# Kernel optimization log

Measured on AMD Instinct MI355X. Metric: run time of the kernel, lower is better.

## Reference

```python
"""Hybrid bidirectional encoder trunk: DEPTH layers of parallel head-group token mixing (MLA + multi-scale pooling + chunked spatial gating) and a SwiGLU FFN.

Inputs:
  x          (BATCH, SEQ, D_MODEL) float32 residual stream
  positions  (BATCH, SEQ) int32 token positions (used by the decoupled rotary key/query)
  per-layer parameters stacked on a leading DEPTH axis, plus a final RMSNorm gain.
Output: (BATCH, SEQ, D_MODEL) float32.
"""
import jax, jax.numpy as jnp
from jax import lax

D_MODEL = 1024
BATCH = 4
SEQ = 8192
DEPTH = 2

MLA_HEADS = 8
QK_NOPE_DIM = 64
QK_ROPE_DIM = 32
V_HEAD_DIM = 64
Q_LORA_RANK = 384
KV_LORA_RANK = 256
ROPE_THETA = 10000.0
Q_BLOCK = 128
MLA_WIDTH = MLA_HEADS * V_HEAD_DIM
POOL_WINDOWS = (2, 4, 8, 16)
POOL_GROUP_DIM = 64
POOL_WIDTH = len(POOL_WINDOWS) * POOL_GROUP_DIM
SG_HEADS = 4
SG_HEAD_DIM = 64
SG_WIDTH = SG_HEADS * SG_HEAD_DIM
SG_CHUNK = 128
D_MIX = MLA_WIDTH + POOL_WIDTH + SG_WIDTH
IN_COLS = Q_LORA_RANK + KV_LORA_RANK + QK_ROPE_DIM + POOL_WIDTH + 2 * SG_WIDTH
D_FF = -(-(8 * D_MODEL) // (3 * 256)) * 256
EPS = 1e-6


def rmsnorm(x, g):
    xf = x.astype(jnp.float32)
    y = xf * lax.rsqrt(jnp.mean(xf * xf, axis=-1, keepdims=True) + EPS)
    return (y * g.astype(jnp.float32)).astype(x.dtype)


def rope_tables(positions):
    inv_freq = ROPE_THETA ** (-jnp.arange(0, QK_ROPE_DIM, 2, dtype=jnp.float32) / QK_ROPE_DIM)
    ang = positions.astype(jnp.float32)[..., None] * inv_freq
    return jnp.cos(ang), jnp.sin(ang)


def apply_rope(t, cos, sin):
    tf = t.astype(jnp.float32)
    half = QK_ROPE_DIM // 2
    t1, t2 = tf[..., :half], tf[..., half:]
    out = jnp.concatenate([t1 * cos - t2 * sin, t1 * sin + t2 * cos], axis=-1)
    return out.astype(t.dtype)


def mla_mixer(h_q, h_kv, k_rope_in, positions, q_norm_g, kv_norm_g, w_uq, w_ukv):
    B, S, _ = h_q.shape
    cq = rmsnorm(h_q, q_norm_g)
    q = jnp.einsum('bsr,rn->bsn', cq, w_uq).reshape(B, S, MLA_HEADS, QK_NOPE_DIM + QK_ROPE_DIM)
    q_nope, q_rope = q[..., :QK_NOPE_DIM], q[..., QK_NOPE_DIM:]
    ckv = rmsnorm(h_kv, kv_norm_g)
    kv = jnp.einsum('bsr,rn->bsn', ckv, w_ukv).reshape(B, S, MLA_HEADS, QK_NOPE_DIM + V_HEAD_DIM)
    k_nope, v = kv[..., :QK_NOPE_DIM], kv[..., QK_NOPE_DIM:]
    cos, sin = rope_tables(positions)
    q_rope = apply_rope(q_rope, cos[:, :, None, :], sin[:, :, None, :])
    k_rope = apply_rope(k_rope_in, cos, sin)
    scale = (QK_NOPE_DIM + QK_ROPE_DIM) ** -0.5
    nb = S // Q_BLOCK

    def blockify(t):
        return jnp.moveaxis(t.reshape(B, nb, Q_BLOCK, *t.shape[2:]), 1, 0)

    def attend(blk):
        qn, qr = blk
        s = (jnp.einsum('bqhd,bkhd->bhqk', qn, k_nope)
             + jnp.einsum('bqhr,bkr->bhqk', qr, k_rope))
        p = jax.nn.softmax(s.astype(jnp.float32) * scale, axis=-1).astype(v.dtype)
        return jnp.einsum('bhqk,bkhd->bqhd', p, v)

    o = lax.map(attend, (blockify(q_nope), blockify(q_rope)))
    return jnp.moveaxis(o, 0, 1).reshape(B, S, MLA_WIDTH)


def pool_mixer(h, w_pool, pool_scale):
    B, S, _ = h.shape
    hf = h.astype(jnp.float32)
    cs = jnp.concatenate([jnp.zeros((B, 1, POOL_WIDTH), jnp.float32), lax.cumsum(hf, axis=1)], axis=1)
    t = jnp.arange(S)
    outs = []
    for g, w in enumerate(POOL_WINDOWS):
        left = w // 2
        right = w - 1 - left
        lo = jnp.clip(t - left, 0, S)
        hi = jnp.clip(t + right + 1, 0, S)
        sl = slice(g * POOL_GROUP_DIM, (g + 1) * POOL_GROUP_DIM)
        csg = cs[:, :, sl]
        mean = (csg[:, hi] - csg[:, lo]) / (hi - lo).astype(jnp.float32)[None, :, None]
        d = (mean - hf[:, :, sl]).astype(h.dtype)
        outs.append(jnp.einsum('bsc,cd->bsd', d, w_pool[g]))
    return jnp.concatenate(outs, axis=-1) * pool_scale


def sg_mixer(h_uv, sg_norm_g, w_s, b_s):
    B, S, _ = h_uv.shape
    z = jax.nn.gelu(h_uv)
    u, v = z[..., :SG_WIDTH], z[..., SG_WIDTH:]
    v = rmsnorm(v.reshape(B, S, SG_HEADS, SG_HEAD_DIM), sg_norm_g.reshape(SG_HEADS, SG_HEAD_DIM))
    vc = v.reshape(B, S // SG_CHUNK, SG_CHUNK, SG_HEADS, SG_HEAD_DIM)
    mixed = jnp.einsum('gpq,bcqgd->bcpgd', w_s, vc) + b_s.T[None, None, :, :, None]
    return u * mixed.reshape(B, S, SG_WIDTH)


def setup_inputs(seed: int = 0) -> dict:
    key = jax.random.key(seed)
    ks = jax.random.split(key, 20)
    f32 = jnp.float32

    def nrm(k, shape, fan_in):
        return jax.random.normal(k, shape, f32) * (fan_in ** -0.5)

    def gain(k, shape):
        return 1.0 + 0.05 * jax.random.normal(k, shape, f32)

    x = jax.random.normal(ks[0], (BATCH, SEQ, D_MODEL), f32)
    positions = jnp.broadcast_to(jnp.arange(SEQ, dtype=jnp.int32), (BATCH, SEQ))
    return {
        "x": x,
        "positions": positions,
        "mix_norm": gain(ks[1], (DEPTH, D_MODEL)),
        "w_in": nrm(ks[2], (DEPTH, D_MODEL, IN_COLS), D_MODEL),
        "q_norm": gain(ks[3], (DEPTH, Q_LORA_RANK)),
        "kv_norm": gain(ks[4], (DEPTH, KV_LORA_RANK)),
        "w_uq": nrm(ks[5], (DEPTH, Q_LORA_RANK, MLA_HEADS * (QK_NOPE_DIM + QK_ROPE_DIM)), Q_LORA_RANK),
        "w_ukv": nrm(ks[6], (DEPTH, KV_LORA_RANK, MLA_HEADS * (QK_NOPE_DIM + V_HEAD_DIM)), KV_LORA_RANK),
        "w_pool": nrm(ks[7], (DEPTH, len(POOL_WINDOWS), POOL_GROUP_DIM, POOL_GROUP_DIM), POOL_GROUP_DIM),
        "pool_scale": gain(ks[8], (DEPTH, POOL_WIDTH)),
        "sg_norm": gain(ks[9], (DEPTH, SG_WIDTH)),
        "w_s": nrm(ks[10], (DEPTH, SG_HEADS, SG_CHUNK, SG_CHUNK), SG_CHUNK),
        "b_s": 1.0 + 0.05 * jax.random.normal(ks[11], (DEPTH, SG_HEADS, SG_CHUNK), f32),
        "w_o": nrm(ks[12], (DEPTH, D_MIX, D_MODEL), D_MIX),
        "ffn_norm": gain(ks[13], (DEPTH, D_MODEL)),
        "w_gate": nrm(ks[14], (DEPTH, D_MODEL, D_FF), D_MODEL),
        "w_up": nrm(ks[15], (DEPTH, D_MODEL, D_FF), D_MODEL),
        "w_down": nrm(ks[16], (DEPTH, D_FF, D_MODEL), D_FF),
        "final_norm": gain(ks[17], (D_MODEL,)),
    }


def reference(x, positions, mix_norm, w_in, q_norm, kv_norm, w_uq, w_ukv, w_pool, pool_scale,
              sg_norm, w_s, b_s, w_o, ffn_norm, w_gate, w_up, w_down, final_norm):
    o1 = Q_LORA_RANK
    o2 = o1 + KV_LORA_RANK
    o3 = o2 + QK_ROPE_DIM
    o4 = o3 + POOL_WIDTH
    for l in range(DEPTH):
        h = rmsnorm(x, mix_norm[l])
        p = jnp.einsum('bsd,dn->bsn', h, w_in[l])
        a = mla_mixer(p[..., :o1], p[..., o1:o2], p[..., o2:o3], positions,
                      q_norm[l], kv_norm[l], w_uq[l], w_ukv[l])
        b = pool_mixer(p[..., o3:o4], w_pool[l], pool_scale[l])
        c = sg_mixer(p[..., o4:], sg_norm[l], w_s[l], b_s[l])
        mix = jnp.concatenate([a, b, c], axis=-1)
        x = x + jnp.einsum('bsn,nd->bsd', mix, w_o[l])
        h = rmsnorm(x, ffn_norm[l])
        g = jnp.einsum('bsd,df->bsf', h, w_gate[l])
        u = jnp.einsum('bsd,df->bsf', h, w_up[l])
        x = x + jnp.einsum('bsf,fd->bsd', jax.nn.silu(g) * u, w_down[l])
    return rmsnorm(x, final_norm)
```

## Files before the change

kernel.hip:

```cpp
#include <hip/hip_runtime.h>
#include <hip/hip_cooperative_groups.h>
#include <cstdio>
#include <cstdint>
namespace cg = cooperative_groups;

#ifndef MK_MULTI
#define MK_MULTI 0
#endif

namespace pg8 {
#define PG8_LAS __attribute__((address_space(3)))
typedef unsigned short bf16_t;
typedef short bf16x8 __attribute__((ext_vector_type(8)));
typedef float f32x4 __attribute__((ext_vector_type(4)));
typedef unsigned u32x4 __attribute__((ext_vector_type(4)));
constexpr int BM = 256, BK = 64, HALF = 128, HTB = HALF * BK * 2  , STAGE_BYTES = 8 * HTB, NXCD = 8, WGM = 8;

__host__ __device__ __forceinline__ int lds_byte(int r, int c) { const int st = (r >> 4) * 2 + (c >> 5), rr = r & 15, cc = c & 31, ob = rr * 64 + cc * 2; return st * 1024 + (ob ^ (((ob >> 9) & 1) << 5)); }
__host__ __device__ __forceinline__ void stage_rc(int b, int& R, int& C) { const int st = b / 1024, sb = b % 1024, swz = sb ^ (((sb >> 9) & 1) << 5); R = (st >> 1) * 16 + swz / 64; C = (st & 1) * 32 + (swz % 64) / 2; }
__host__ __device__ __forceinline__ int perm32(int rho) { const int n = rho >> 4, i = rho & 15; return 8 * (i >> 2) + 4 * n + (i & 3); }

struct Unit { int pm, pn; };
struct Gemm { const bf16_t* A; const bf16_t* Bt; int M, N, K; };

// ... 27 lines not shown
                const float sc = __builtin_amdgcn_rsqf(rss[row] * (1.f / 1024.f) + 1e-6f);
#pragma unroll
                for (int bj = 0; bj < 2; ++bj) *(u32x4*)(rowp + bj * HALF) = pack8(acc[ai][bj][m][0] * sc, acc[ai][bj][m][1] * sc); asm volatile("" ::: "memory"); }
    }
};
struct EpiQ {
    static constexpr bool PERM = true, AFTER_DRAIN = false;
    bf16_t* Q; const float* rope; float c2;
    __device__ __forceinline__ void operator()(const f32x4 (&acc)[2][2][4][2], const Unit& u, int wr, int wc, int fr_, int fq_) const {
        int fr = fr_, fq = fq_; asm volatile("" : "+v"(fr), "+v"(fq));
        const int row0 = u.pm * BM + wr * 64 + fr;
#pragma unroll
        for (int bj = 0; bj < 2; ++bj) {
            const int col = u.pn * BM + bj * HALF + wc * 32 + 8 * fq; const int h = col / 96, j = col - h * 96;
#pragma unroll
            for (int ai = 0; ai < 2; ++ai)
#pragma unroll
                for (int m = 0; m < 4; ++m) {
                    const int row = row0 + ai * HALF + m * 16; const int b = row >> 13, s = row & (SEQ_ - 1);
                    f32x4 v0 = acc[ai][bj][m][0], v1 = acc[ai][bj][m][1];
                    if (j >= 64) {
                        const f32x4* cs = (const f32x4*)(rope + ((size_t)row * 16 + ((j - 64) >> 1)) * 2);
                        const f32x4 c01 = cs[0], c23 = cs[1];
                        f32x4 w0, w1;
                        w0[0] = v0[0] * c01[0] - v0[1] * c01[1]; w0[1] = v0[0] * c01[1] + v0[1] * c01[0];
                        w0[2] = v0[2] * c01[2] - v0[3] * c01[3]; w0[3] = v0[2] * c01[3] + v0[3] * c01[2];
                        w1[0] = v1[0] * c23[0] - v1[1] * c23[1]; w1[1] = v1[0] * c23[1] + v1[1] * c23[0];
                        w1[2] = v1[2] * c23[2] - v1[3] * c23[3]; w1[3] = v1[2] * c23[3] + v1[3] * c23[2];
                        v0 = w0; v1 = w1;
                    }
                    v0 = v0 * c2; v1 = v1 * c2;
                    *(u32x4*)(Q + ((size_t)(b * NH_ + h) * SEQ_ + s) * 96 + j) = pack8(v0, v1); asm volatile("" ::: "memory");
                }
        }
    }
};
struct EpiKV {
    static constexpr bool PERM = true, AFTER_DRAIN = false;
    bf16_t* Kb; bf16_t* Vb;
    __device__ __forceinline__ void operator()(const f32x4 (&acc)[2][2][4][2], const Unit& u, int wr, int wc, int fr_, int fq_) const {
        int fr = fr_, fq = fq_; asm volatile("" : "+v"(fr), "+v"(fq));
        const int row0 = u.pm * BM + wr * 64 + fr;
#pragma unroll
        for (int bj = 0; bj < 2; ++bj) {
            const int col = u.pn * BM + bj * HALF + wc * 32 + 8 * fq; const int h = col >> 7, j = col & 127;
#pragma unroll
            for (int ai = 0; ai < 2; ++ai)
#pragma unroll
                for (int m = 0; m < 4; ++m) {
                    const int row = row0 + ai * HALF + m * 16; const int b = row >> 13, s = row & (SEQ_ - 1);
                    const size_t tok = (size_t)(b * NH_ + h) * SEQ_ + s;
                    bf16_t* dst = (j < 64) ? (Kb + tok * 96 + j) : (Vb + tok * 64 + (j - 64));
                    *(u32x4*)dst = pack8(acc[ai][bj][m][0], acc[ai][bj][m][1]); asm volatile("" ::: "memory");
                }
        }
    }
};
template <bool RESB, bool OUTF, bool STATS> struct EpiRes {
    static constexpr bool PERM = true, AFTER_DRAIN = false;
    const float* res; float* out; int ldc; bf16_t* xb; float* rss;
    __device__ __forceinline__ void operator()(const f32x4 (&acc)[2][2][4][2], const Unit& u, int wr, int wc, int fr_, int fq_) const {
        int fr = fr_, fq = fq_; asm volatile("" : "+v"(fr), "+v"(fq));
        const int row0 = u.pm * BM + wr * 64 + fr, col0 = u.pn * BM + wc * 32 + 8 * fq, lane = fq * 16 + fr;
#pragma unroll
        for (int ai = 0; ai < 2; ++ai)
#pragma unroll
            for (int m = 0; m < 4; ++m) { const int row = row0 + ai * HALF + m * 16; const size_t off = (size_t)row * ldc + col0; float ss = 0.f;
#pragma unroll
                for (int bj = 0; bj < 2; ++bj) {
                    f32x4 r0, r1;
                    if (RESB) { const u32x4 w = *(const u32x4*)(xb + off + bj * HALF);
                        r0[0] = __builtin_bit_cast(float, w.x << 16); r0[1] = __builtin_bit_cast(float, w.x & 0xffff0000u); r0[2] = __builtin_bit_cast(float, w.y << 16); r0[3] = __builtin_bit_cast(float, w.y & 0xffff0000u);
                        r1[0] = __builtin_bit_cast(float, w.z << 16); r1[1] = __builtin_bit_cast(float, w.z & 0xffff0000u); r1[2] = __builtin_bit_cast(float, w.w << 16); r1[3] = __builtin_bit_cast(float, w.w & 0xffff0000u); }
                    else { r0 = *(const f32x4*)(res + off + bj * HALF); r1 = *(const f32x4*)(res + off + bj * HALF + 4); }
                    const f32x4 y0 = r0 + acc[ai][bj][m][0], y1 = r1 + acc[ai][bj][m][1];
                    if (OUTF) { *(f32x4*)(out + off + bj * HALF) = y0; *(f32x4*)(out + off + bj * HALF + 4) = y1; }
                    else *(u32x4*)(xb + off + bj * HALF) = pack8(y0, y1);
                    if (STATS) ss += (y0[0] * y0[0] + y0[1] * y0[1]) + (y0[2] * y0[2] + y0[3] * y0[3]) + (y1[0] * y1[0] + y1[1] * y1[1]) + (y1[2] * y1[2] + y1[3] * y1[3]); }
                if (STATS) {
                    ss += __builtin_bit_cast(float, __builtin_amdgcn_ds_bpermute((lane ^ 16) << 2, __builtin_bit_cast(int, ss)));
                    ss += __builtin_bit_cast(float, __builtin_amdgcn_ds_bpermute((lane ^ 32) << 2, __builtin_bit_cast(int, ss)));
                    if (fq == 0) atomicAdd(rss + row, ss);
                }
                asm volatile("" ::: "memory"); }
    }
};
struct EpiGU {
    static constexpr bool PERM = true, AFTER_DRAIN = false;
    bf16_t* O; int ldc; const float* rss;
    __device__ __forceinline__ void operator()(const f32x4 (&acc)[2][2][4][2], const Unit& u, int wr, int wc, int fr_, int fq_) const {
        int fr = fr_, fq = fq_; asm volatile("" : "+v"(fr), "+v"(fq));
        const int row0 = u.pm * BM + wr * 64 + fr, col0 = u.pn * HALF + wc * 32 + 8 * fq;
#pragma unroll
        for (int ai = 0; ai < 2; ++ai)
#pragma unroll
            for (int m = 0; m < 4; ++m) { const int row = row0 + ai * HALF + m * 16;
                const float sc = __builtin_amdgcn_rsqf(rss[row] * (1.f / 1024.f) + 1e-6f);
                f32x4 o[2];
#pragma unroll
                for (int n = 0; n < 2; ++n)
#pragma unroll
                    for (int j = 0; j < 4; ++j) { const float g = acc[ai][0][m][n][j] * sc, up = acc[ai][1][m][n][j] * sc;
                        o[n][j] = g * __builtin_amdgcn_rcpf(1.f + __builtin_amdgcn_exp2f(-1.4426950408889634f * g)) * up; }
                *(u32x4*)(O + (size_t)row * ldc + col0) = pack8(o[0], o[1]); asm volatile("" ::: "memory");
            }
    }
};

template <class Epi, class Sched, bool ALIGN_EPI = false, bool SP2 = false>
__device__ __forceinline__ void gemm_phase(PG8_LAS unsigned char* lds, const Gemm g, const Sched& S, const Epi& E, const int tid) {
    const int wid = __builtin_amdgcn_readfirstlane(tid >> 6), lane = tid & 63, wr = wid >> 2, wc = wid & 3, fr = lane & 15, fq = lane >> 4;
    const int K = g.K, nt = K / BK;
    unsigned voffA[2], voffB[2];
#pragma unroll
    for (int i = 0; i < 2; ++i) { int R, C; stage_rc(tid * 16 + i * 8192, R, C); const int Rb = Epi::PERM ? ((R & ~31) + perm32(R & 31)) : R;
        voffA[i] = (unsigned)(R * K + C) * 2u; voffB[i] = (unsigned)(Rb * K + C) * 2u; }
    const size_t kstep = (size_t)(BK * 2);
    const size_t hstep = (size_t)HALF * K * 2;
    const size_t tstep = 2 * hstep;
    const unsigned ldsw = (unsigned)wid * 1024u;
    const int aoff = lds_byte(wr * 64 + fr, fq * 8), boff = lds_byte(wc * 32 + fr, fq * 8);
#define PG8_SA(b, h) (((b) * 2 + (h)) * HTB)
#define PG8_SB(b, h) ((4 + (b) * 2 + (h)) * HTB)
#define PG8_STAGE(bufoff, gbase, voff) do { _Pragma("unroll") for (int _i = 0; _i < 2; ++_i) \
        __builtin_amdgcn_global_load_lds((const unsigned*)((const char*)(gbase) + (voff)[_i]), (PG8_LAS unsigned*)(lds + (bufoff) + ldsw + _i * 8192), 16, 0, 0); } while (0)
#define PG8_LDA(dst, b, h) do { _Pragma("unroll") for (int m = 0; m < 4; ++m) _Pragma("unroll") for (int k = 0; k < 2; ++k) dst[m][k] = *(const PG8_LAS bf16x8*)(lds + PG8_SA(b, h) + aoff + m * 2048 + k * 1024); } while (0)
#define PG8_LDB(dst, b, h) do { _Pragma("unroll") for (int n = 0; n < 2; ++n) _Pragma("unroll") for (int k = 0; k < 2; ++k) dst[n][k] = *(const PG8_LAS bf16x8*)(lds + PG8_SB(b, h) + boff + n * 2048 + k * 1024); } while (0)
#define PG8_MMA(ai, bj, At, Bt) do { __builtin_amdgcn_s_setprio(1); _Pragma("unroll") for (int m = 0; m < 4; ++m) _Pragma("unroll") for (int n = 0; n < 2; ++n) _Pragma("unroll") for (int k = 0; k < 2; ++k) \
        acc[ai][bj][m][n] = __builtin_amdgcn_mfma_f32_16x16x32_bf16(Bt[n][k], At[m][k], acc[ai][bj][m][n], 0, 0, 0); __builtin_amdgcn_s_setprio(0); } while (0)
#define PG8_WAIT_V(n) asm volatile("s_waitcnt vmcnt(" #n ")" ::: "memory")
#define PG8_WAIT_L(n) asm volatile("s_waitcnt lgkmcnt(" #n ")" ::: "memory")
#define PG8_BAR __builtin_amdgcn_s_barrier()
#define PG8_SCHED __builtin_amdgcn_sched_barrier(0)
    Unit cur, nxt; int ui = 0;
    if (!S.next(0, cur)) return;
    f32x4 acc[2][2][4][2];
#pragma unroll
    for (int a = 0; a < 2; ++a)
#pragma unroll
        for (int b = 0; b < 2; ++b)
#pragma unroll
            for (int m = 0; m < 4; ++m)
#pragma unroll
                for (int n = 0; n < 2; ++n) acc[a][b][m][n] = (f32x4){0.f, 0.f, 0.f, 0.f};
    bf16x8 At[4][2], B0[2][2], B1[2][2];
    const char* cA = (const char*)g.A + (size_t)cur.pm * tstep; const char* cB = (const char*)g.Bt + (size_t)cur.pn * tstep;
    S.a_ready(cur);
    if constexpr (SP2) {
        PG8_STAGE(PG8_SB(0, 0), cB, voffB); PG8_STAGE(PG8_SB(0, 1), cB + hstep, voffB); PG8_STAGE(PG8_SA(0, 0), cA, voffA); PG8_STAGE(PG8_SA(0, 1), cA + hstep, voffA);
        if (wr == 1) PG8_BAR;
        PG8_WAIT_V(2); PG8_BAR;
        PG8_STAGE(PG8_SB(1, 0), cB + kstep, voffB); PG8_STAGE(PG8_SA(1, 0), cA + kstep, voffA); PG8_STAGE(PG8_SB(1, 1), cB + hstep + kstep, voffB);
        PG8_WAIT_V(6); PG8_BAR;
    } else {
        PG8_STAGE(PG8_SB(0, 0), cB, voffB); PG8_STAGE(PG8_SA(0, 0), cA, voffA); PG8_STAGE(PG8_SB(0, 1), cB + hstep, voffB); PG8_STAGE(PG8_SA(0, 1), cA + hstep, voffA);
        if (wr == 1) PG8_BAR;
        PG8_WAIT_V(4); PG8_BAR;
        PG8_STAGE(PG8_SB(1, 0), cB + kstep, voffB); PG8_STAGE(PG8_SA(1, 0), cA + kstep, voffA); PG8_STAGE(PG8_SB(1, 1), cB + hstep + kstep, voffB);
        PG8_WAIT_V(6); PG8_BAR;
    }
    for (;;) {
        const bool has_next = S.next(ui + 1, nxt);
        const char* nA = has_next ? (const char*)g.A + (size_t)nxt.pm * tstep : cA; const char* nB = has_next ? (const char*)g.Bt + (size_t)nxt.pn * tstep : cB;
#pragma unroll 1
        for (int t = 0; t < nt; t += 2) {
            const bool last = (t == nt - 2);
// ... 257 lines not shown
      } else {
        const float dm = (j == 0) ? pmax : fmaxf(pmax, 0.f);
        alpha = (j == 0) ? 0.f : __builtin_amdgcn_exp2f(-dm);
        m_reg += dm;
#pragma unroll
        for (int r = 0; r < 16; ++r) { s0[r] = __builtin_amdgcn_exp2f(s0[r] - dm); ps += s0[r]; }
#pragma unroll
        for (int r = 0; r < 16; ++r) { s1[r] = __builtin_amdgcn_exp2f(s1[r] - dm); ps += s1[r]; }
#pragma unroll
        for (int r = 0; r < 16; ++r) negm[r] = -m_reg;
      }
      { auto rr = __builtin_amdgcn_permlane32_swap(__float_as_uint(ps), __float_as_uint(ps), false, false);
        ps = __uint_as_float(rr[0]) + __uint_as_float(rr[1]); }
      l_reg = l_reg * alpha + ps;
      if (__any(alpha < 1.f)) { if (hi == 0) al_l[r32] = alpha; asm volatile("s_waitcnt lgkmcnt(0)" ::: "memory");
#pragma unroll
        for (int d = 0; d < 2; ++d)
#pragma unroll
          for (int r = 0; r < 16; ++r) o[d][r] *= al_l[crow(r, hi)]; }
#define PK4(P, BASE, OUT) do { unsigned a0 = cvtpk(P[BASE + 0], P[BASE + 1]), a1 = cvtpk(P[BASE + 2], P[BASE + 3]);   \
    unsigned b0 = cvtpk(P[BASE + 4], P[BASE + 5]), b1 = cvtpk(P[BASE + 6], P[BASE + 7]);                              \
    auto r0 = __builtin_amdgcn_permlane32_swap(a0, b0, false, false); auto r1 = __builtin_amdgcn_permlane32_swap(a1, b1, false, false); \
    u32x4 w = {r0[0], r1[0], r0[1], r1[1]}; OUT = *reinterpret_cast<bf16x8*>(&w); } while (0)
      PK4(s0, 0, pa0); PK4(s0, 8, pa1); PK4(s1, 0, pa2); PK4(s1, 8, pa3);
#undef PK4
      const int nk = j + 2;
      if (VAR != 11) {
        const int wk = (rk == 0) ? 2 : rk - 1;
        const int wv = (rk == 2) ? 0 : rk + 1;
        if (nk - 1 < NT) WRITEV(wv);
        if (nk < NT) { WRITEK(wk); if (VAR != 1) LOADV(nk); }
        if (nk + 1 < NT && VAR != 1) LOADK(nk + 1);
      }
    }
    if (g == 1) __syncthreads();
    rv = rk; rk = (rk == 2) ? 0 : rk + 1;
  }
  {
    const LAS char* vp = vb + ((NT - 1) % 3) * SHM_V;
    s16x4 vl[2][4], vh[2][4];
#pragma unroll
    for (int d0 = 0; d0 < 2; ++d0)
#pragma unroll
      for (int ks = 0; ks < 4; ++ks) { vl[d0][ks] = vtr(vp + v_rd_off(d0, ks, 0)); vh[d0][ks] = vtr(vp + v_rd_off(d0, ks, 1)); }
    o[0] = __builtin_amdgcn_mfma_f32_32x32x16_bf16(pa0, PK(vl[0][0], vh[0][0]), o[0], 0, 0, 0);
    o[1] = __builtin_amdgcn_mfma_f32_32x32x16_bf16(pa0, PK(vl[1][0], vh[1][0]), o[1], 0, 0, 0);
    o[0] = __builtin_amdgcn_mfma_f32_32x32x16_bf16(pa1, PK(vl[0][1], vh[0][1]), o[0], 0, 0, 0);
    o[1] = __builtin_amdgcn_mfma_f32_32x32x16_bf16(pa1, PK(vl[1][1], vh[1][1]), o[1], 0, 0, 0);
    o[0] = __builtin_amdgcn_mfma_f32_32x32x16_bf16(pa2, PK(vl[0][2], vh[0][2]), o[0], 0, 0, 0);
    o[1] = __builtin_amdgcn_mfma_f32_32x32x16_bf16(pa2, PK(vl[1][2], vh[1][2]), o[1], 0, 0, 0);
    o[0] = __builtin_amdgcn_mfma_f32_32x32x16_bf16(pa3, PK(vl[0][3], vh[0][3]), o[0], 0, 0, 0);
    o[1] = __builtin_amdgcn_mfma_f32_32x32x16_bf16(pa3, PK(vl[1][3], vh[1][3]), o[1], 0, 0, 0);
#undef PK
  }
  if (g == 0) __syncthreads();
  if (hi == 0) li_l[r32] = l_reg; asm volatile("s_waitcnt lgkmcnt(0)" ::: "memory");
  float rli[16];
#pragma unroll
  for (int r = 0; r < 16; ++r) rli[r] = __builtin_amdgcn_rcpf(li_l[crow(r, hi)]);
  bf16* Ow = Ob + (size_t)(wid * QBLK) * ldo;
#pragma unroll
  for (int r = 0; r < 16; ++r) { const int orow = crow(r, hi);
#pragma unroll
    for (int d0 = 0; d0 < 2; ++d0) Ow[(size_t)orow * ldo + d0 * 32 + r32] = (bf16)(cvtpk(o[d0][r] * rli[r], 0.f) & 0xffffu); }
  __syncthreads();
#undef LOADK
#undef LOADV
#undef WRITEK
#undef WRITEV
}
}

constexpr int T_ = 32768, SEQ = 8192, NB = 4, NH = 8, DM = 1024, DFF = 2816, DEPTH = 2;
constexpr int NP = 1536;
constexpr float EPS = 1e-6f;
constexpr int O_Q = 0, O_KV = 384, O_KR = 640, O_POOL = 672, O_SGU = 928, O_SGV = 1184;
constexpr size_t MiB = 1u << 20;
constexpr size_t W_IN = 0, W_UQ = W_IN + (size_t)NP * 1024 * 2, W_UKV = W_UQ + (size_t)768 * 384 * 2, W_O = W_UKV + (size_t)1024 * 256 * 2,
                 W_GU = W_O + (size_t)1024 * 1024 * 2, W_DN = W_GU + (size_t)5632 * 1024 * 2, W_S = W_DN + (size_t)1024 * 2816 * 2, W_LAYER = 23 * MiB;
static_assert(W_S + 4 * 128 * 128 * 2 <= W_LAYER, "weight block");
constexpr size_t WS_W = 1 * MiB, WS_ROPE = 48 * MiB, WS_XA = 52 * MiB, WS_HB = 180 * MiB, WS_K = 52 * MiB  , WS_P = 244 * MiB, WS_Q = 244 * MiB,
                 WS_CQ = 340 * MiB, WS_CKV = 364 * MiB, WS_MIX = 380 * MiB, WS_V = 444 * MiB, WS_ACT = 244 * MiB, WS_END = 476 * MiB;
constexpr int LDS_BYTES = 131072 + 1024;
constexpr int N_PHASES = 16;
constexpr size_t WS_RSS = 65536;
constexpr size_t CTL_BYTES = 1 * MiB;

struct Args {
    const float* x; const int* pos; const float* mix_norm; const float* w_in; const float* q_norm; const float* kv_norm; const float* w_uq; const float* w_ukv;
    const float* w_pool; const float* pool_scale; const float* sg_norm; const float* w_s; const float* b_s; const float* w_o; const float* ffn_norm;
    const float* w_gate; const float* w_up; const float* w_down; const float* final_norm; float* out; unsigned char* ws; int ph_lo, ph_hi;
};

template <int MAP> __device__ __forceinline__ int map_row(int c, int extra) {
    if (MAP == 0) return c;
    if (MAP == 1) { const int h = c / 96, j = c - h * 96; if (j < 64) return c; const int i = j - 64; return h * 96 + 64 + 2 * (i & 15) + (i >> 4); }
    return (c >> 7) * 256 + extra * 128 + (c & 127);
}
template <int MAP>
__device__ __forceinline__ void transpose_item(const float* __restrict__ W, int K, int N, bf16* __restrict__ WT, LAS float* scr, int kb, int nb, int lane, int extra, const float* __restrict__ gk = nullptr) {
    const int k0 = 64 * kb, n0 = 32 * nb;
#pragma unroll 8
    for (int i = 0; i < 32; ++i) { const int kk = 2 * i + (lane >> 5); scr[kk * 33 + (lane & 31)] = W[(size_t)(k0 + kk) * N + n0 + (lane & 31)] * (gk ? gk[k0 + kk] : 1.f); }
    LDS_WAIT(); asm volatile("" ::: "memory");
    const int c = lane & 7;
#pragma unroll
    for (int j = 0; j < 4; ++j) { const int n = (lane >> 3) + 8 * j; const LAS float* s = scr + (8 * c) * 33 + n;
        u32x4 o; o.x = cvtpk(s[0 * 33], s[1 * 33]); o.y = cvtpk(s[2 * 33], s[3 * 33]); o.z = cvtpk(s[4 * 33], s[5 * 33]); o.w = cvtpk(s[6 * 33], s[7 * 33]);
        *(u32x4*)(WT + (size_t)map_row<MAP>(n0 + n, extra) * K + k0 + 8 * c) = o; }
    LDS_WAIT(); asm volatile("" ::: "memory");
}
__device__ __forceinline__ void prep_phase(const Args& a, LAS unsigned char* lds, const int tid, const int bx, const int G) {
    const int lane = tid & 63, wave = tid >> 6;
    LAS float* scr = (LAS float*)(lds + wave * 16384);
    const int gw = bx * 8 + wave, NGW = G * 8;
    constexpr int I0 = 16 * 45, I1 = 6 * 24, I2 = 4 * 32, I3 = 12 * 32, I4 = 16 * 88, I5 = I4, I6 = 44 * 32, IL = I0 + I1 + I2 + I3 + I4 + I5 + I6;
    for (int it = gw; it < DEPTH * IL; it += NGW) {
        const int l = it / IL; int r = it - l * IL; unsigned char* wl = a.ws + WS_W + (size_t)l * W_LAYER;
        if (r < I0) { transpose_item<0>(a.w_in + (size_t)l * 1024 * 1440, 1024, 1440, (bf16*)(wl + W_IN), scr, r / 45, r % 45, lane, 0, a.mix_norm + l * 1024); continue; } r -= I0;
        if (r < I1) { transpose_item<1>(a.w_uq + (size_t)l * 384 * 768, 384, 768, (bf16*)(wl + W_UQ), scr, r / 24, r % 24, lane, 0); continue; } r -= I1;
        if (r < I2) { transpose_item<0>(a.w_ukv + (size_t)l * 256 * 1024, 256, 1024, (bf16*)(wl + W_UKV), scr, r / 32, r % 32, lane, 0); continue; } r -= I2;
        if (r < I3) { int kb = r / 32; if (kb >= 8) kb += 4; transpose_item<0>(a.w_o + (size_t)l * 1024 * 1024, 1024, 1024, (bf16*)(wl + W_O), scr, kb, r % 32, lane, 0); continue; } r -= I3;
        if (r < I4) { transpose_item<2>(a.w_gate + (size_t)l * 1024 * 2816, 1024, 2816, (bf16*)(wl + W_GU), scr, r / 88, r % 88, lane, 0, a.ffn_norm + l * 1024); continue; } r -= I4;
        if (r < I5) { transpose_item<2>(a.w_up + (size_t)l * 1024 * 2816, 1024, 2816, (bf16*)(wl + W_GU), scr, r / 88, r % 88, lane, 1, a.ffn_norm + l * 1024); continue; } r -= I5;
        transpose_item<0>(a.w_down + (size_t)l * 2816 * 1024, 2816, 1024, (bf16*)(wl + W_DN), scr, r / 32, r % 32, lane, 0);
    }
    const int gt = bx * 512 + tid, NGT = G * 512;
    for (int i = gt; i < DEPTH * 12288; i += NGT) { const int l = i / 12288, c = i - l * 12288;
        *(u32x4*)(a.ws + WS_W + (size_t)l * W_LAYER + W_IN + (size_t)1440 * 1024 * 2 + (size_t)c * 16) = (u32x4){0u, 0u, 0u, 0u}; }
    for (int i = gt; i < DEPTH * 8192; i += NGT) { const int l = i / 8192, c = i - l * 8192; const float* s = a.w_s + (size_t)l * 65536 + (size_t)c * 8;
        const f32x4 v0 = *(const f32x4*)s, v1 = *(const f32x4*)(s + 4); u32x4 o; o.x = cvtpk(v0[0], v0[1]); o.y = cvtpk(v0[2], v0[3]); o.z = cvtpk(v1[0], v1[1]); o.w = cvtpk(v1[2], v1[3]);
        *(u32x4*)(a.ws + WS_W + (size_t)l * W_LAYER + W_S + (size_t)c * 16) = o; }
    for (int i = gt; i < DEPTH * 32768; i += NGT) { const int l = i >> 15, r = i & 32767, n = r & 1023, g = (r >> 10) & 3, cb = r >> 12;
        const float* wp = a.w_pool + ((size_t)(l * 4 + g) * 64 + cb * 8) * 64; const float* ps = a.pool_scale + l * 256 + g * 64; const float* wo = a.w_o + (size_t)l * 1024 * 1024 + (size_t)(512 + g * 64) * 1024 + n;
        float acc[8] = {0.f, 0.f, 0.f, 0.f, 0.f, 0.f, 0.f, 0.f};
        for (int d = 0; d < 64; ++d) { const float w = ps[d] * wo[(size_t)d * 1024];
#pragma unroll
            for (int e = 0; e < 8; ++e) acc[e] += wp[e * 64 + d] * w; }
        *(u32x4*)(a.ws + WS_W + (size_t)l * W_LAYER + W_O + ((size_t)n * 1024 + 512 + g * 64 + cb * 8) * 2) = pack8f(acc); }
    for (int i = gt; i < T_ * 16; i += NGT) { const int t = i >> 4, p = i & 15;
        const float inv = __builtin_amdgcn_exp2f(-(float)p * (13.287712379549449f / 16.f));
        const double rev = (double)a.pos[t] * (double)inv * 0.15915494309189535;
        const float fr = (float)(rev - __builtin_rint(rev));
        f32x2 cs; cs.x = __builtin_amdgcn_cosf(fr); cs.y = __builtin_amdgcn_sinf(fr);
        *(f32x2*)(a.ws + WS_ROPE + (size_t)i * 8) = cs; }
    for (int m = gw; m < T_; m += NGW) {
        const f32x4* xr = (const f32x4*)(a.x + (size_t)m * DM) + lane; u32x2* o = (u32x2*)((bf16*)(a.ws + WS_HB) + (size_t)m * DM) + lane;
        f32x4 v[4]; float ss = 0.f;
#pragma unroll
        for (int j = 0; j < 4; ++j) { v[j] = xr[64 * j]; ss += (v[j].x * v[j].x + v[j].y * v[j].y) + (v[j].z * v[j].z + v[j].w * v[j].w); }
#pragma unroll
        for (int j = 0; j < 4; ++j) { u32x2 w; w.x = cvtpk(v[j].x, v[j].y); w.y = cvtpk(v[j].z, v[j].w); o[64 * j] = w; }
        ss = wave_sum(ss, lane);
        if (lane == 0) ((float*)(a.ws + WS_RSS))[m] = ss;
    }
}

template <bool F32OUT>
__device__ __forceinline__ void norm_phase(const float* __restrict__ x, const float* __restrict__ g, void* outp, const int tid, const int bx, const int G) {
    const int lane = tid & 63, wave = tid >> 6, gw = bx * 8 + wave, NGW = G * 8;
    f32x4 gv[4];
#pragma unroll
    for (int j = 0; j < 4; ++j) gv[j] = *(const f32x4*)(g + 4 * lane + 256 * j);
    for (int m = gw; m < T_; m += NGW) {
        const f32x4* xr = (const f32x4*)(x + (size_t)m * DM) + lane;
        f32x4 v[4]; float s = 0.f;
#pragma unroll
// ... 87 lines not shown
#pragma unroll
            for (int i = 0; i < 8; ++i) {
                const int s = sf + i; const int lo = s - left < 0 ? 0 : s - left, hi = s + right + 1 > SEQ ? SEQ : s + right + 1;
                float fi[8], fo[8], fs[8], d[8]; unpack8(ein[i], fi); unpack8(eout[i], fo); unpack8(eself[i], fs);
                const float inv = 1.f / (float)(hi - lo);
#pragma unroll
                for (int e = 0; e < 8; ++e) { acc[e] += fi[e]; d[e] = acc[e] * inv - fs[e]; acc[e] -= fo[e]; }
                *(u32x4*)(MIX + (size_t)(b * SEQ + s) * DM + 512 + cch * 8) = pack8f(d);
            }
        }
        bf16* vT = (bf16*)lds;
        u32x4 zb[8];
#pragma unroll
        for (int it = 0; it < 8; ++it) zb[it] = *(const u32x4*)(P + (size_t)(t0 + it * 16 + (tid >> 5)) * NP + O_SGV + gC * 64 + d0C);
#pragma unroll
        for (int it = 0; it < 8; ++it) {
            const int tok = it * 16 + (tid >> 5);
            float z[8]; unpack8(zb[it], z);
            float ss = 0.f;
#pragma unroll
            for (int e = 0; e < 8; ++e) { z[e] = gelu_tanh(z[e]); ss += z[e] * z[e]; }
            ss += shx(ss, lane, 1); ss += shx(ss, lane, 2); ss += shx(ss, lane, 4);
            const float r = rsqrtf(ss * (1.f / 64.f) + EPS);
#pragma unroll
            for (int e = 0; e < 8; ++e) vT[(size_t)(gC * 64 + d0C + e) * VT_ROW + tok] = (bf16)(cvtpk(z[e] * r * g3[e], 0.f) & 0xffffu);
        }
        __syncthreads();
        {
            const int g = wave >> 1, ph = (wave & 1) * 64, fr = lane & 15, fq = lane >> 4;
            f32x4 acc[4][4];
#pragma unroll
            for (int m = 0; m < 4; ++m)
#pragma unroll
                for (int n = 0; n < 4; ++n) acc[m][n] = (f32x4){0.f, 0.f, 0.f, 0.f};
#pragma unroll
            for (int kk = 0; kk < 4; ++kk) {
                bf16x8 va[4], wb[4];
#pragma unroll
                for (int m = 0; m < 4; ++m) va[m] = *(const bf16x8*)(vT + (size_t)(g * 64 + m * 16 + fr) * VT_ROW + kk * 32 + fq * 8);
#pragma unroll
                for (int n = 0; n < 4; ++n) wb[n] = *(const bf16x8*)(Wsb + ((size_t)(g * 128 + ph + n * 16 + fr)) * 128 + kk * 32 + fq * 8);
#pragma unroll
                for (int m = 0; m < 4; ++m)
#pragma unroll
                    for (int n = 0; n < 4; ++n) acc[m][n] = __builtin_amdgcn_mfma_f32_16x16x32_bf16(va[m], wb[n], acc[m][n], 0, 0, 0);
            }
#pragma unroll
            for (int n = 0; n < 4; ++n) { const int p = ph + n * 16 + fr; const float bias = bs[g * 128 + p]; const size_t t = (size_t)(t0 + p);
#pragma unroll
                for (int m = 0; m < 4; ++m) { const int d = 16 * m + 4 * fq;
                    const u32x2 uu = *(const u32x2*)(P + t * NP + O_SGU + g * 64 + d);
                    const float u0 = gelu_tanh(bflo(uu.x)), u1 = gelu_tanh(bfhi(uu.x)), u2 = gelu_tanh(bflo(uu.y)), u3 = gelu_tanh(bfhi(uu.y));
                    u32x2 o; o.x = cvtpk(u0 * (acc[m][n][0] + bias), u1 * (acc[m][n][1] + bias)); o.y = cvtpk(u2 * (acc[m][n][2] + bias), u3 * (acc[m][n][3] + bias));
                    *(u32x2*)(MIX + t * DM + 768 + g * 64 + d) = o; } }
        }
        __syncthreads();
    }
}

template <int VAR> __device__ __forceinline__ void attn_phase(const Args& a, char* lds, const int tid, const int bx, const int G) {
    const bf16* Q = (const bf16*)(a.ws + WS_Q); const bf16* Kb = (const bf16*)(a.ws + WS_K); const bf16* Vb = (const bf16*)(a.ws + WS_V); bf16* MIX = (bf16*)(a.ws + WS_MIX);
    for (int i = 0;; ++i) {
        int bh, qb;
        if ((G & 7) == 0) { const int sl = i * (G >> 3) + (bx >> 3); if (sl >= 128) break; bh = (sl >> 5) * 8 + (bx & 7); qb = sl & 31; }
        else { const int u = i * G + bx; if (u >= 1024) break; bh = u >> 5; qb = u & 31; }
        const int b = bh >> 3, h = bh & 7;
        att::attn_unit<VAR>(Q + ((size_t)bh * SEQ + qb * 256) * 96, Kb + (size_t)bh * SEQ * 96, Vb + (size_t)bh * SEQ * 64, MIX + ((size_t)(b * SEQ + qb * 256)) * DM + h * 64, DM, lds, tid, (qb * 4) & 127);
    }
}

#ifndef EN_MASK
#define EN_MASK 0xffff
#endif
#define EN(i) (((EN_MASK) >> (i)) & 1)
template <class Epi> __device__ __forceinline__ void run_gemm(LAS unsigned char* ldsl, const void* A, const void* Bt, int N, int K, const Epi& E, int tid, int bx, int G) {
    asm volatile("" : "+v"(tid));
    pg8::Gemm g{(const pg8::bf16_t*)A, (const pg8::bf16_t*)Bt, T_, N, K}; pg8::StaticOrder S; S.init(T_, N, G, bx);
    pg8::gemm_phase<Epi, pg8::StaticOrder, true, true>(ldsl, g, S, E, tid);
}
#define AS4 __attribute__((address_space(4)))
#ifndef DBL_MASK
#define DBL_MASK 0
#endif
constexpr int dbl_bit(int ph) { return (ph == 0) ? 0 : (ph == N_PHASES - 1) ? 15 : ((ph - 1) % 7 == 0) ? 2 : ((ph - 1) % 7 == 1) ? 3 : ((ph - 1) % 7 == 2) ? 4 : ((ph - 1) % 7 == 3) ? 6 : ((ph - 1) % 7 == 5) ? 8 : 15; }
#ifndef BAR_REPS
#define BAR_REPS 1
#endif
#ifndef ATT_VAR
#define ATT_VAR 0
#endif
#define DBLP(PH) (((DBL_MASK) >> dbl_bit(PH)) & 1)
template <int PH, int VAR> __device__ __forceinline__ void run_phase(LAS unsigned char* ldsl, unsigned char* lds_raw, const int wave_s) {
    int zv = 0; asm volatile("" : "+v"(zv));
    int tid = wave_s * 64 + (int)__builtin_amdgcn_mbcnt_hi(~0u, __builtin_amdgcn_mbcnt_lo(~0u, (unsigned)zv)); asm volatile("" : "+v"(tid));
    int bx = blockIdx.x, G = gridDim.x, koff = 0; asm volatile("" : "+s"(bx), "+s"(G), "+s"(koff));
#if defined(__HIP_DEVICE_COMPILE__)
    const Args a = *(const AS4 Args*)((const AS4 char*)__builtin_amdgcn_kernarg_segment_ptr() + koff);
#else
    const Args a{};
#endif
    if (PH == 0) { if (EN(0)) prep_phase(a, ldsl, tid, bx, G); }
    else if (PH == N_PHASES - 1) { if (EN(1)) norm_phase<true>(a.out, a.final_norm, a.out, tid, bx, G); }
    else {
        constexpr int l = (PH - 1) / 7, k = (PH - 1) % 7;
        unsigned char* wl = a.ws + WS_W + (size_t)l * W_LAYER;
        float* rss0 = (float*)(a.ws + WS_RSS) + (size_t)(l * 2) * T_; float* rss1 = rss0 + T_;
        if (k == 0) { if (EN(2)) { pg8::EpiStore E{(pg8::bf16_t*)(a.ws + WS_P), NP, rss0}; run_gemm(ldsl, a.ws + WS_HB, wl + W_IN, NP, DM, E, tid, bx, G); } }
        else if (k == 1) { if (EN(3)) mixprep_phase(a, l, (char*)lds_raw, tid, bx, G); }
        else if (k == 2) {
            if (EN(4)) { pg8::EpiQ E{(pg8::bf16_t*)(a.ws + WS_Q), (const float*)(a.ws + WS_ROPE), 0.10206207261596575f * 1.4426950408889634f}; run_gemm(ldsl, a.ws + WS_CQ, wl + W_UQ, 768, 384, E, tid, bx, G); }
            if (EN(5)) { asm volatile("" : "+v"(tid)); pg8::EpiKV E{(pg8::bf16_t*)(a.ws + WS_K), (pg8::bf16_t*)(a.ws + WS_V)}; run_gemm(ldsl, a.ws + WS_CKV, wl + W_UKV, 1024, 256, E, tid, bx, G); }
        }
        else if (k == 3) { if (EN(6)) attn_phase<VAR>(a, (char*)lds_raw, tid, bx, G); }
        else if (k == 4) { if (EN(7)) {
            if (l == 0) { pg8::EpiRes<false, false, true> E{a.x, nullptr, DM, (pg8::bf16_t*)(a.ws + WS_HB), rss1}; run_gemm(ldsl, a.ws + WS_MIX, wl + W_O, DM, DM, E, tid, bx, G); }
            else { pg8::EpiRes<true, false, true> E{nullptr, nullptr, DM, (pg8::bf16_t*)(a.ws + WS_HB), rss1}; run_gemm(ldsl, a.ws + WS_MIX, wl + W_O, DM, DM, E, tid, bx, G); } } }
        else if (k == 5) { if (EN(8)) { pg8::EpiGU E{(pg8::bf16_t*)(a.ws + WS_ACT), DFF, rss1}; run_gemm(ldsl, a.ws + WS_HB, wl + W_GU, 2 * DFF, DM, E, tid, bx, G); } }
        else { if (EN(7)) {
            if (l + 1 < DEPTH) { pg8::EpiRes<true, false, true> E{nullptr, nullptr, DM, (pg8::bf16_t*)(a.ws + WS_HB), rss1 + T_}; run_gemm(ldsl, a.ws + WS_ACT, wl + W_DN, DM, DFF, E, tid, bx, G); }
            else { pg8::EpiRes<true, true, false> E{nullptr, a.out, DM, (pg8::bf16_t*)(a.ws + WS_HB), nullptr}; run_gemm(ldsl, a.ws + WS_ACT, wl + W_DN, DM, DFF, E, tid, bx, G); } } }
    }
}
#define XB_TMO      128
#define XB_XCNT(j)  (256  + 64 * (j))
#define XB_XSUB(j)  (1280 + 64 * (j))
#define XB_XGEN(j)  (2304 + 64 * (j))
#define XB_TOP      3328
#define XB_TOPGEN   3392
#define XB_SPIN_CAP (1u << 22)
__device__ __forceinline__ unsigned xb_ld(unsigned* p)              { return __hip_atomic_load(p, __ATOMIC_RELAXED, __HIP_MEMORY_SCOPE_AGENT); }
__device__ __forceinline__ unsigned xb_add(unsigned* p, unsigned v) { return __hip_atomic_fetch_add(p, v, __ATOMIC_RELAXED, __HIP_MEMORY_SCOPE_AGENT); }
__device__ __forceinline__ unsigned xb_xcc_id() { return (unsigned)__builtin_amdgcn_s_getreg((3 << 11) | 20) & 0xFu; }
#define XB_SPIN(cond, bar) do { unsigned _sp = 0; while (cond) { __builtin_amdgcn_s_sleep(1); \
    if ((++_sp & 255u) == 0u) { if (xb_ld(&(bar)[XB_TMO])) break; if (_sp > XB_SPIN_CAP) { atomicAdd(&(bar)[XB_TMO], 1u); break; } } } } while (0)
__device__ __forceinline__ bool is_thread0(const int wave_s) {
    if (wave_s != 0) return false;
    int zv = 0; asm volatile("" : "+v"(zv));
    return __builtin_amdgcn_mbcnt_hi(~0u, __builtin_amdgcn_mbcnt_lo(~0u, (unsigned)zv)) == 0;
}
__device__ __forceinline__ void xcd_barrier_complete(unsigned* bar, unsigned x, unsigned G, unsigned& nloc, unsigned& nx) {
    unsigned sum, cnt, mine, sp = 0u;
    for (;;) {
        sum = 0u; cnt = 0u; mine = 0u;
#pragma unroll
        for (unsigned j = 0; j < 16; ++j) { const unsigned c = xb_ld(&bar[XB_XCNT(j)]); sum += c; cnt += (c > 0u) ? 1u : 0u; mine = (j == x) ? c : mine; }
        if (sum == G) break;
        __builtin_amdgcn_s_sleep(1);
        if ((++sp & 255u) == 0u) { if (xb_ld(&bar[XB_TMO])) break; if (sp > XB_SPIN_CAP) { atomicAdd(&bar[XB_TMO], 1u); break; } }
    }
    nloc = mine > 0u ? mine : 1u; nx = cnt > 0u ? cnt : 1u;
}
__device__ __forceinline__ void grid_barrier(unsigned* bar, const int wave_s, const unsigned x, volatile LAS unsigned* st, const unsigned G) {
    asm volatile("s_waitcnt vmcnt(0)" ::: "memory");
    __syncthreads();
    if (is_thread0(wave_s)) {
        __builtin_amdgcn_s_waitcnt(0);
        unsigned nloc = st[0], nx = st[1];
        if (nloc == 0u) { xcd_barrier_complete(bar, x, G, nloc, nx); st[0] = nloc; st[1] = nx; }
        const unsigned old = xb_add(&bar[XB_XSUB(x)], 1u);
        const unsigned gen = old / nloc;
        if (old + 1u == (gen + 1u) * nloc) {
            __builtin_amdgcn_fence(__ATOMIC_RELEASE, "agent");
            asm volatile("s_waitcnt vmcnt(0)" ::: "memory");
            const unsigned og = xb_add(&bar[XB_TOP], 1u);
            const unsigned tg = og / nx;
            if (og + 1u == (tg + 1u) * nx) xb_add(&bar[XB_TOPGEN], 1u);
            else XB_SPIN(xb_ld(&bar[XB_TOPGEN]) == tg, bar);
            __builtin_amdgcn_fence(__ATOMIC_ACQUIRE, "agent");
            xb_add(&bar[XB_XGEN(x)], 1u);
            asm volatile("s_waitcnt vmcnt(0)" ::: "memory");
        } else {
            XB_SPIN(xb_ld(&bar[XB_XGEN(x)]) == gen, bar);
            __builtin_amdgcn_fence(__ATOMIC_ACQUIRE, "agent");
            asm volatile("s_waitcnt vmcnt(0)" ::: "memory");
        }
    }
    __syncthreads();
}
__global__ void __launch_bounds__(512, 2) fwd(Args ka) {
    extern __shared__ __attribute__((aligned(16))) unsigned char lds_raw[];
    const int lo = ka.ph_lo, hi = ka.ph_hi;
    if (lo < 0) cg::this_grid().sync();
    LAS unsigned char* ldsl = (LAS unsigned char*)lds_raw;
    const int wave_s = __builtin_amdgcn_readfirstlane((int)(threadIdx.x >> 6));
    unsigned* bar = (unsigned*)ka.ws + 4096;
    const unsigned G0 = gridDim.x;
    volatile LAS unsigned* st = (volatile LAS unsigned*)(ldsl + 131072 + 64);
    const unsigned xcc = xb_xcc_id();
    if (is_thread0(wave_s)) { st[0] = 0u; st[1] = 0u; (void)xb_add(&bar[XB_XCNT(xcc)], 1u); }
    __syncthreads();
#define STEP(PH) if (lo <= (PH) && (PH) < hi) { if (DBLP(PH)) { run_phase<PH, ATT_VAR>(ldsl, lds_raw, wave_s); __syncthreads(); } run_phase<PH, 0>(ldsl, lds_raw, wave_s); if ((PH) + 1 < hi) { for (int rep_ = 0; rep_ < BAR_REPS; ++rep_) grid_barrier(bar, wave_s, xcc, st, G0); } }
    STEP(0) STEP(1) STEP(2) STEP(3) STEP(4) STEP(5) STEP(6) STEP(7) STEP(8) STEP(9)
    STEP(10) STEP(11) STEP(12) STEP(13) STEP(14) STEP(15)
#undef STEP
}

extern "C" void kernel_launch(void* const* d_in, const int* in_sizes, int n_in, void* d_out, int out_size, void* d_ws, size_t ws_size, hipStream_t stream) {
    static int grid = 0;
    if (grid == 0) {
        if (n_in != 19 || in_sizes[0] != T_ * DM || out_size != T_ * DM || ws_size < WS_END) {
            fprintf(stderr, "kernel_launch: shape mismatch n_in %d in0 %d out %d ws %zu (need %zu)\n", n_in, n_in > 0 ? in_sizes[0] : -1, out_size, ws_size, (size_t)WS_END); grid = -1; return; }
        int dev = 0, cus = 0, per_cu = 0;
        if (hipGetDevice(&dev) != hipSuccess || hipDeviceGetAttribute(&cus, hipDeviceAttributeMultiprocessorCount, dev) != hipSuccess) { grid = -1; return; }
        if (hipFuncSetAttribute((const void*)fwd, hipFuncAttributeMaxDynamicSharedMemorySize, LDS_BYTES) != hipSuccess) { fprintf(stderr, "kernel_launch: hipFuncSetAttribute failed\n"); grid = -1; return; }
        if (hipOccupancyMaxActiveBlocksPerMultiprocessor(&per_cu, (const void*)fwd, 512, LDS_BYTES) != hipSuccess || per_cu < 1) { fprintf(stderr, "kernel_launch: occupancy query says %d\n", per_cu); per_cu = 1; }
        (void)hipGetLastError();
        grid = cus;
    }
    if (grid < 0) return;
    Args a{};
    a.x = (const float*)d_in[0]; a.pos = (const int*)d_in[1]; a.mix_norm = (const float*)d_in[2]; a.w_in = (const float*)d_in[3]; a.q_norm = (const float*)d_in[4];
    a.kv_norm = (const float*)d_in[5]; a.w_uq = (const float*)d_in[6]; a.w_ukv = (const float*)d_in[7]; a.w_pool = (const float*)d_in[8]; a.pool_scale = (const float*)d_in[9];
    a.sg_norm = (const float*)d_in[10]; a.w_s = (const float*)d_in[11]; a.b_s = (const float*)d_in[12]; a.w_o = (const float*)d_in[13]; a.ffn_norm = (const float*)d_in[14];
    a.w_gate = (const float*)d_in[15]; a.w_up = (const float*)d_in[16]; a.w_down = (const float*)d_in[17]; a.final_norm = (const float*)d_in[18];
    a.out = (float*)d_out; a.ws = (unsigned char*)d_ws;
    if (hipMemsetAsync(d_ws, 0, CTL_BYTES, stream) != hipSuccess) { fprintf(stderr, "kernel_launch: memset failed\n"); return; }
#if MK_MULTI
    for (int ph = 0; ph < N_PHASES; ++ph) { a.ph_lo = ph; a.ph_hi = ph + 1; void* args[] = {&a};
        hipError_t e = hipLaunchCooperativeKernel((const void*)fwd, dim3(grid), dim3(512), args, LDS_BYTES, stream);
        if (e != hipSuccess) { fprintf(stderr, "kernel_launch: launch ph %d failed: %s\n", ph, hipGetErrorString(e)); return; } }
#else
    a.ph_lo = 0; a.ph_hi = N_PHASES; void* args[] = {&a};
    hipError_t e = hipLaunchCooperativeKernel((const void*)fwd, dim3(grid), dim3(512), args, LDS_BYTES, stream);
    if (e != hipSuccess) fprintf(stderr, "kernel_launch: cooperative launch failed: %s (grid %d)\n", hipGetErrorString(e), grid);
#endif
}
```

Before: 3.375 ms.

## Fuse final RMSNorm into last down-projection GEMM epilogue with per-row-block counters

Removes the separate final norm phase and its grid barrier. The last down-projection epilogue now accumulates row sum-of-squares atomically, then waits on a per-row-tile counter until all N tiles for that row block have contributed, and writes the normalized output directly. This avoids a write and re-read of the full fp32 output. The cost is an in-kernel spin-wait that depends on every N tile of a row block being scheduled or already done, which risks deadlock or stalls if the static tile order puts those tiles behind the waiting ones. The residual is also read from bf16 a second time, and the counters are never visibly reset between calls.

```diff
diff --git a/kernel.hip b/kernel.hip
--- a/kernel.hip
+++ b/kernel.hip
@@ -133,6 +133,55 @@
                     ss += __builtin_bit_cast(float, __builtin_amdgcn_ds_bpermute((lane ^ 32) << 2, __builtin_bit_cast(int, ss)));
                     if (fq == 0) atomicAdd(rss + row, ss);
                 }
+                asm volatile("" ::: "memory"); }
+    }
+};
+struct EpiFinal {
+    static constexpr bool PERM = true, AFTER_DRAIN = false;
+    const bf16_t* xb; float* out; int ldc; float* rss; unsigned* cnt; const float* g; int ntn;
+    __device__ __forceinline__ void operator()(const f32x4 (&acc)[2][2][4][2], const Unit& u, int wr, int wc, int fr_, int fq_) const {
+        int fr = fr_, fq = fq_; asm volatile("" : "+v"(fr), "+v"(fq));
+        const int row0 = u.pm * BM + wr * 64 + fr, col0 = u.pn * BM + wc * 32 + 8 * fq, lane = fq * 16 + fr;
+#pragma unroll
+        for (int ai = 0; ai < 2; ++ai)
+#pragma unroll
+            for (int m = 0; m < 4; ++m) { const int row = row0 + ai * HALF + m * 16; const size_t off = (size_t)row * ldc + col0; float ss = 0.f;
+#pragma unroll
+                for (int bj = 0; bj < 2; ++bj) { const u32x4 w = *(const u32x4*)(xb + off + bj * HALF);
+                    f32x4 r0, r1;
+                    r0[0] = __builtin_bit_cast(float, w.x << 16); r0[1] = __builtin_bit_cast(float, w.x & 0xffff0000u); r0[2] = __builtin_bit_cast(float, w.y << 16); r0[3] = __builtin_bit_cast(float, w.y & 0xffff0000u);
+                    r1[0] = __builtin_bit_cast(float, w.z << 16); r1[1] = __builtin_bit_cast(float, w.z & 0xffff0000u); r1[2] = __builtin_bit_cast(float, w.w << 16); r1[3] = __builtin_bit_cast(float, w.w & 0xffff0000u);
+                    const f32x4 y0 = r0 + acc[ai][bj][m][0], y1 = r1 + acc[ai][bj][m][1];
+                    ss += (y0[0] * y0[0] + y0[1] * y0[1]) + (y0[2] * y0[2] + y0[3] * y0[3]) + (y1[0] * y1[0] + y1[1] * y1[1]) + (y1[2] * y1[2] + y1[3] * y1[3]); }
+                ss += __builtin_bit_cast(float, __builtin_amdgcn_ds_bpermute((lane ^ 16) << 2, __builtin_bit_cast(int, ss)));
+                ss += __builtin_bit_cast(float, __builtin_amdgcn_ds_bpermute((lane ^ 32) << 2, __builtin_bit_cast(int, ss)));
+                if (fq == 0) atomicAdd(rss + row, ss);
+                asm volatile("" ::: "memory"); }
+        asm volatile("s_waitcnt vmcnt(0)" ::: "memory");
+        __syncthreads();
+        if (wr == 0 && wc == 0 && lane == 0) {
+            unsigned* c = cnt + 16 * u.pm;
+            __builtin_amdgcn_fence(__ATOMIC_RELEASE, "agent");
+            asm volatile("s_waitcnt vmcnt(0)" ::: "memory");
+            __hip_atomic_fetch_add(c, 1u, __ATOMIC_RELAXED, __HIP_MEMORY_SCOPE_AGENT);
+            unsigned sp = 0;
+            while (__hip_atomic_load(c, __ATOMIC_RELAXED, __HIP_MEMORY_SCOPE_AGENT) < (unsigned)ntn) { __builtin_amdgcn_s_sleep(1); if (++sp > (1u << 22)) break; }
+            __builtin_amdgcn_fence(__ATOMIC_ACQUIRE, "agent");
+            asm volatile("s_waitcnt vmcnt(0)" ::: "memory");
+        }
+        __syncthreads();
+#pragma unroll
+        for (int ai = 0; ai < 2; ++ai)
+#pragma unroll
+            for (int m = 0; m < 4; ++m) { const int row = row0 + ai * HALF + m * 16; const size_t off = (size_t)row * ldc + col0;
+                const float sc = __builtin_amdgcn_rsqf(__hip_atomic_load(rss + row, __ATOMIC_RELAXED, __HIP_MEMORY_SCOPE_AGENT) * (1.f / 1024.f) + 1e-6f);
+#pragma unroll
+                for (int bj = 0; bj < 2; ++bj) { const u32x4 w = *(const u32x4*)(xb + off + bj * HALF);
+                    f32x4 r0, r1;
+                    r0[0] = __builtin_bit_cast(float, w.x << 16); r0[1] = __builtin_bit_cast(float, w.x & 0xffff0000u); r0[2] = __builtin_bit_cast(float, w.y << 16); r0[3] = __builtin_bit_cast(float, w.y & 0xffff0000u);
+                    r1[0] = __builtin_bit_cast(float, w.z << 16); r1[1] = __builtin_bit_cast(float, w.z & 0xffff0000u); r1[2] = __builtin_bit_cast(float, w.w << 16); r1[3] = __builtin_bit_cast(float, w.w & 0xffff0000u);
+                    const f32x4 g0 = *(const f32x4*)(g + col0 + bj * HALF), g1 = *(const f32x4*)(g + col0 + bj * HALF + 4);
+                    *(f32x4*)(out + off + bj * HALF) = (r0 + acc[ai][bj][m][0]) * sc * g0; *(f32x4*)(out + off + bj * HALF + 4) = (r1 + acc[ai][bj][m][1]) * sc * g1; }
                 asm volatile("" ::: "memory"); }
     }
 };
@@ -556,7 +605,7 @@
 constexpr size_t WS_W = 1 * MiB, WS_ROPE = 48 * MiB, WS_XA = 52 * MiB, WS_HB = 180 * MiB, WS_K = 52 * MiB  , WS_P = 244 * MiB, WS_Q = 244 * MiB,
                  WS_CQ = 340 * MiB, WS_CKV = 364 * MiB, WS_MIX = 380 * MiB, WS_V = 444 * MiB, WS_ACT = 244 * MiB, WS_END = 476 * MiB;
 constexpr int LDS_BYTES = 131072 + 1024;
-constexpr int N_PHASES = 16;
+constexpr int N_PHASES = 15;
 constexpr size_t WS_RSS = 65536;
 constexpr size_t CTL_BYTES = 1 * MiB;
 
@@ -810,7 +859,7 @@
 #ifndef DBL_MASK
 #define DBL_MASK 0
 #endif
-constexpr int dbl_bit(int ph) { return (ph == 0) ? 0 : (ph == N_PHASES - 1) ? 15 : ((ph - 1) % 7 == 0) ? 2 : ((ph - 1) % 7 == 1) ? 3 : ((ph - 1) % 7 == 2) ? 4 : ((ph - 1) % 7 == 3) ? 6 : ((ph - 1) % 7 == 5) ? 8 : 15; }
+constexpr int dbl_bit(int ph) { return (ph == 0) ? 0 : ((ph - 1) % 7 == 0) ? 2 : ((ph - 1) % 7 == 1) ? 3 : ((ph - 1) % 7 == 2) ? 4 : ((ph - 1) % 7 == 3) ? 6 : ((ph - 1) % 7 == 5) ? 8 : 15; }
 #ifndef BAR_REPS
 #define BAR_REPS 1
 #endif
@@ -828,7 +877,6 @@
     const Args a{};
 #endif
     if (PH == 0) { if (EN(0)) prep_phase(a, ldsl, tid, bx, G); }
-    else if (PH == N_PHASES - 1) { if (EN(1)) norm_phase<true>(a.out, a.final_norm, a.out, tid, bx, G); }
     else {
         constexpr int l = (PH - 1) / 7, k = (PH - 1) % 7;
         unsigned char* wl = a.ws + WS_W + (size_t)l * W_LAYER;
@@ -846,7 +894,7 @@
         else if (k == 5) { if (EN(8)) { pg8::EpiGU E{(pg8::bf16_t*)(a.ws + WS_ACT), DFF, rss1}; run_gemm(ldsl, a.ws + WS_HB, wl + W_GU, 2 * DFF, DM, E, tid, bx, G); } }
         else { if (EN(7)) {
             if (l + 1 < DEPTH) { pg8::EpiRes<true, false, true> E{nullptr, nullptr, DM, (pg8::bf16_t*)(a.ws + WS_HB), rss1 + T_}; run_gemm(ldsl, a.ws + WS_ACT, wl + W_DN, DM, DFF, E, tid, bx, G); }
-            else { pg8::EpiRes<true, true, false> E{nullptr, a.out, DM, (pg8::bf16_t*)(a.ws + WS_HB), nullptr}; run_gemm(ldsl, a.ws + WS_ACT, wl + W_DN, DM, DFF, E, tid, bx, G); } } }
+            else { pg8::EpiFinal E{(const pg8::bf16_t*)(a.ws + WS_HB), a.out, DM, rss1 + T_, (unsigned*)(a.ws + 32768), a.final_norm, DM / 256}; run_gemm(ldsl, a.ws + WS_ACT, wl + W_DN, DM, DFF, E, tid, bx, G); } } }
     }
 }
 #define XB_TMO      128
@@ -919,7 +967,7 @@
     __syncthreads();
 #define STEP(PH) if (lo <= (PH) && (PH) < hi) { if (DBLP(PH)) { run_phase<PH, ATT_VAR>(ldsl, lds_raw, wave_s); __syncthreads(); } run_phase<PH, 0>(ldsl, lds_raw, wave_s); if ((PH) + 1 < hi) { for (int rep_ = 0; rep_ < BAR_REPS; ++rep_) grid_barrier(bar, wave_s, xcc, st, G0); } }
     STEP(0) STEP(1) STEP(2) STEP(3) STEP(4) STEP(5) STEP(6) STEP(7) STEP(8) STEP(9)
-    STEP(10) STEP(11) STEP(12) STEP(13) STEP(14) STEP(15)
+    STEP(10) STEP(11) STEP(12) STEP(13) STEP(14)
 #undef STEP
 }
 
```

After: 3.345 ms (median of 2 runs). About the same (-0.9%).
